# Kernel tuning notes

Hardware: AMD Instinct MI355X
Metric: run time of the kernel (lower is better)

## Reference

```python
import jax, jax.numpy as jnp
from jax import lax
import numpy as np

D_MODEL = 1024
BATCH = 2
SEQ = 8192
DEPTH = 1

D_MIX = D_MODEL
ROPE_THETA = 500000.0
Q_BLOCK = 128
NSA_HEADS = 8
NSA_KV_GROUPS = 2
NSA_HPG = NSA_HEADS // NSA_KV_GROUPS
NSA_HEAD_DIM = 64
NSA_ROPE_DIM = NSA_HEAD_DIM // 4
CMP_BLOCK = 32
CMP_STRIDE = 16
CMP_HIDDEN = 4 * NSA_HEAD_DIM
SLC_BLOCK = 64
SLC_TOPK = 16
WINDOW = 512
FORCE_SCORE = 1e9
MLA_HEADS = 8
MLA_NOPE_DIM = 64
MLA_ROPE_DIM = 32
MLA_V_DIM = 64
MLA_Q_RANK = 384
MLA_KV_RANK = 256
D_FF = 2816
ALPHA = (2.0 * DEPTH) ** 0.25
BETA = (8.0 * DEPTH) ** -0.25
N_MOD = 9
EPS = 1e-5

NSA_Q = NSA_HEADS * NSA_HEAD_DIM
NSA_KV = NSA_KV_GROUPS * NSA_HEAD_DIM
NSA_GATE = 3 * NSA_HEADS
IN_SIZES = [NSA_Q] + [NSA_KV] * 6 + [NSA_GATE, MLA_Q_RANK, MLA_KV_RANK, MLA_ROPE_DIM]
D_IN = sum(IN_SIZES)


def layer_norm(x, g, b):
    xf = x.astype(jnp.float32)
    mu = jnp.mean(xf, -1, keepdims=True)
    var = jnp.mean(jnp.square(xf - mu), -1, keepdims=True)
    return ((xf - mu) * lax.rsqrt(var + EPS) * g + b).astype(x.dtype)


def rms_norm(x, g):
    xf = x.astype(jnp.float32)
    return (xf * lax.rsqrt(jnp.mean(xf * xf, -1, keepdims=True) + EPS) * g).astype(x.dtype)


def rope(x, pos, dim):
    half = dim // 2
    inv = ROPE_THETA ** (-jnp.arange(half, dtype=jnp.float32) / half)
    ang = pos.astype(jnp.float32)[:, None] * inv[None, :]
    cos = jnp.cos(ang).astype(x.dtype)
    sin = jnp.sin(ang).astype(x.dtype)
    x1, x2, rest = x[..., :half], x[..., half:dim], x[..., dim:]
    return jnp.concatenate([x1 * cos - x2 * sin, x2 * cos + x1 * sin, rest], axis=-1)


def masked_softmax(s, mask):
    s = jnp.where(mask, s.astype(jnp.float32), -jnp.inf)
    m = jnp.max(s, -1, keepdims=True)
    m = jnp.where(jnp.isfinite(m), m, 0.0)
    e = jnp.where(mask, jnp.exp(s - m), 0.0)
    return e / jnp.maximum(jnp.sum(e, -1, keepdims=True), 1e-30)


def swiglu(u, wg, wu, wd):
    return (jax.nn.silu(u @ wg) * (u @ wu)) @ wd


def compress(kv, pos_emb, w1, w2):
    T = kv.shape[2]
    n_cmp = (T - CMP_BLOCK) // CMP_STRIDE + 1
    idx = np.arange(n_cmp)[:, None] * CMP_STRIDE + np.arange(CMP_BLOCK)[None, :]
    blocks = kv[:, :, idx] + pos_emb
    flat = blocks.reshape(blocks.shape[:3] + (CMP_BLOCK * NSA_HEAD_DIM,))
    return jax.nn.gelu(flat @ w1) @ w2


def gather_blocks(blocks, idx):
    return jax.vmap(jax.vmap(lambda kb, ix: kb[ix]))(blocks, idx)


def nsa_mixer(q, kc, vc, ks, vs, kw, vw, gate_logits, pos,
              cmp_k_pos, cmp_k_w1, cmp_k_w2, cmp_v_pos, cmp_v_w1, cmp_v_w2):
    B, T, _ = q.shape
    nb = T // Q_BLOCK
    scale = NSA_HEAD_DIM ** -0.5
    q = q.reshape(B, T, NSA_KV_GROUPS, NSA_HPG, NSA_HEAD_DIM).transpose(0, 2, 3, 1, 4)
    q = rope(q, pos, NSA_ROPE_DIM)
    gates = jax.nn.sigmoid(gate_logits.reshape(B, T, NSA_KV_GROUPS, NSA_HPG, 3).transpose(0, 2, 3, 1, 4))

    def kv_heads(a):
        return a.reshape(B, T, NSA_KV_GROUPS, NSA_HEAD_DIM).transpose(0, 2, 1, 3)

    kc, vc, ks, vs, kw, vw = [kv_heads(a) for a in (kc, vc, ks, vs, kw, vw)]
    kc, ks, kw = rope(kc, pos, NSA_ROPE_DIM), rope(ks, pos, NSA_ROPE_DIM), rope(kw, pos, NSA_ROPE_DIM)

    k_cmp = compress(kc, cmp_k_pos, cmp_k_w1, cmp_k_w2)
    v_cmp = compress(vc, cmp_v_pos, cmp_v_w1, cmp_v_w2)
    n_cmp = k_cmp.shape[2]
    cmp_start = np.arange(n_cmp) * CMP_STRIDE
    cmp_end = jnp.asarray(cmp_start + CMP_BLOCK - 1)
    n_slc = T // SLC_BLOCK
    n_sel = min(SLC_TOPK, n_slc)
    slc_start = np.arange(n_slc) * SLC_BLOCK
    overlap = jnp.asarray(((cmp_start[:, None] < slc_start[None, :] + SLC_BLOCK) &
                           (cmp_start[:, None] + CMP_BLOCK > slc_start[None, :])).astype(np.float32))
    ks_blk = ks.reshape(B, NSA_KV_GROUPS, n_slc, SLC_BLOCK, NSA_HEAD_DIM)
    vs_blk = vs.reshape(B, NSA_KV_GROUPS, n_slc, SLC_BLOCK, NSA_HEAD_DIM)
    pad = ((0, 0), (0, 0), (WINDOW, 0), (0, 0))
    kw_pad, vw_pad = jnp.pad(kw, pad), jnp.pad(vw, pad)
    jj = jnp.arange(n_slc)

    def block(args):
        i, qb, gb = args
        t = i * Q_BLOCK + jnp.arange(Q_BLOCK)
        s = jnp.einsum('bghqd,bgnd->bghqn', qb, k_cmp) * scale
        p_cmp = masked_softmax(s, cmp_end[None, :] <= t[:, None])
        o_cmp = jnp.einsum('bghqn,bgnd->bghqd', p_cmp.astype(v_cmp.dtype), v_cmp)
        imp = jnp.einsum('bghqn,nj->bgqj', p_cmp, overlap)
        cur = t // SLC_BLOCK
        causal_blk = (jj[None, :] * SLC_BLOCK) <= t[:, None]
        forced = (jj[None, :] == 0) | (jj[None, :] == cur[:, None]) | (jj[None, :] == cur[:, None] - 1)
        imp = jnp.where(forced & causal_blk, FORCE_SCORE, jnp.where(causal_blk, imp, -1.0))
        _, sel = lax.top_k(imp, n_sel)
        k_sel = gather_blocks(ks_blk, sel).reshape(B, NSA_KV_GROUPS, Q_BLOCK, n_sel * SLC_BLOCK, NSA_HEAD_DIM)
        v_sel = gather_blocks(vs_blk, sel).reshape(B, NSA_KV_GROUPS, Q_BLOCK, n_sel * SLC_BLOCK, NSA_HEAD_DIM)
        sel_pos = (sel[..., None] * SLC_BLOCK + jnp.arange(SLC_BLOCK)).reshape(B, NSA_KV_GROUPS, Q_BLOCK, n_sel * SLC_BLOCK)
        m_sel = (sel_pos <= t[None, None, :, None])[:, :, None]
        s = jnp.einsum('bghqd,bgqkd->bghqk', qb, k_sel) * scale
        p_sel = masked_softmax(s, m_sel)
        o_sel = jnp.einsum('bghqk,bgqkd->bghqd', p_sel.astype(v_sel.dtype), v_sel)
        kwb = lax.dynamic_slice_in_dim(kw_pad, i * Q_BLOCK, WINDOW + Q_BLOCK, axis=2)
        vwb = lax.dynamic_slice_in_dim(vw_pad, i * Q_BLOCK, WINDOW + Q_BLOCK, axis=2)
        s_pos = i * Q_BLOCK - WINDOW + jnp.arange(WINDOW + Q_BLOCK)
        diff = t[:, None] - s_pos[None, :]
        m_win = (s_pos[None, :] >= 0) & (diff >= 0) & (diff < WINDOW)
        s = jnp.einsum('bghqd,bgkd->bghqk', qb, kwb) * scale
        p_win = masked_softmax(s, m_win)
        o_win = jnp.einsum('bghqk,bgkd->bghqd', p_win.astype(vwb.dtype), vwb)
        gb = gb.astype(qb.dtype)
        return gb[..., 0:1] * o_cmp + gb[..., 1:2] * o_sel + gb[..., 2:3] * o_win

    qbs = jnp.moveaxis(q.reshape(B, NSA_KV_GROUPS, NSA_HPG, nb, Q_BLOCK, NSA_HEAD_DIM), 3, 0)
    gbs = jnp.moveaxis(gates.reshape(B, NSA_KV_GROUPS, NSA_HPG, nb, Q_BLOCK, 3), 3, 0)
    out = lax.map(block, (jnp.arange(nb), qbs, gbs))
    out = jnp.moveaxis(out, 0, 3).reshape(B, NSA_KV_GROUPS, NSA_HPG, T, NSA_HEAD_DIM)
    return out.transpose(0, 3, 1, 2, 4).reshape(B, T, NSA_HEADS * NSA_HEAD_DIM)


def mla_mixer(cq, ckv, k_rope, pos, q_norm_g, kv_norm_g, w_uq, w_ukv):
    B, T, _ = cq.shape
    nb = T // Q_BLOCK
    scale = (MLA_NOPE_DIM + MLA_ROPE_DIM) ** -0.5
    q = (rms_norm(cq, q_norm_g) @ w_uq).reshape(B, T, MLA_HEADS, MLA_NOPE_DIM + MLA_ROPE_DIM).transpose(0, 2, 1, 3)
    q_nope, q_rope = q[..., :MLA_NOPE_DIM], rope(q[..., MLA_NOPE_DIM:], pos, MLA_ROPE_DIM)
    kv = (rms_norm(ckv, kv_norm_g) @ w_ukv).reshape(B, T, MLA_HEADS, MLA_NOPE_DIM + MLA_V_DIM).transpose(0, 2, 1, 3)
    k_nope, v = kv[..., :MLA_NOPE_DIM], kv[..., MLA_NOPE_DIM:]
    k_rope = rope(k_rope, pos, MLA_ROPE_DIM)
    key_pos = jnp.arange(T)

    def block(args):
        i, qn, qr = args
        t = i * Q_BLOCK + jnp.arange(Q_BLOCK)
        s = (jnp.einsum('bhqd,bhkd->bhqk', qn, k_nope) + jnp.einsum('bhqd,bkd->bhqk', qr, k_rope)) * scale
        p = masked_softmax(s, key_pos[None, :] <= t[:, None])
        return jnp.einsum('bhqk,bhkd->bhqd', p.astype(v.dtype), v)

    qn_b = jnp.moveaxis(q_nope.reshape(B, MLA_HEADS, nb, Q_BLOCK, MLA_NOPE_DIM), 2, 0)
    qr_b = jnp.moveaxis(q_rope.reshape(B, MLA_HEADS, nb, Q_BLOCK, MLA_ROPE_DIM), 2, 0)
    out = lax.map(block, (jnp.arange(nb), qn_b, qr_b))
    out = jnp.moveaxis(out, 0, 2).reshape(B, MLA_HEADS, T, MLA_V_DIM)
    return out.transpose(0, 2, 1, 3).reshape(B, T, MLA_HEADS * MLA_V_DIM)


def setup_inputs(seed: int = 0) -> dict:
    key = jax.random.key(seed)
    ks = jax.random.split(key, 24)
    n = lambda k, shape, s: jax.random.normal(k, shape, jnp.float32) * s
    L = DEPTH
    return {
        "x": n(ks[0], (BATCH, SEQ, D_MODEL), 1.0),
        "c": n(ks[1], (BATCH, D_MODEL), 1.0),
        "w_ada": n(ks[2], (L, D_MODEL, N_MOD * D_MODEL), 0.25 * D_MODEL ** -0.5),
        "b_ada": n(ks[3], (L, N_MOD * D_MODEL), 0.01),
        "ln_g": 1.0 + n(ks[4], (L, 3, D_MODEL), 0.02),
        "ln_b": n(ks[5], (L, 3, D_MODEL), 0.02),
        "ffn1_wg": n(ks[6], (L, D_MODEL, D_FF), D_MODEL ** -0.5),
        "ffn1_wu": n(ks[7], (L, D_MODEL, D_FF), D_MODEL ** -0.5),
        "ffn1_wd": n(ks[8], (L, D_FF, D_MODEL), BETA * D_FF ** -0.5),
        "w_in": n(ks[9], (L, D_MODEL, D_IN), D_MODEL ** -0.5),
        "cmp_k_pos": n(ks[10], (L, CMP_BLOCK, NSA_HEAD_DIM), 0.02),
        "cmp_k_w1": n(ks[11], (L, CMP_BLOCK * NSA_HEAD_DIM, CMP_HIDDEN), (CMP_BLOCK * NSA_HEAD_DIM) ** -0.5),
        "cmp_k_w2": n(ks[12], (L, CMP_HIDDEN, NSA_HEAD_DIM), CMP_HIDDEN ** -0.5),
        "cmp_v_pos": n(ks[13], (L, CMP_BLOCK, NSA_HEAD_DIM), 0.02),
        "cmp_v_w1": n(ks[14], (L, CMP_BLOCK * NSA_HEAD_DIM, CMP_HIDDEN), (CMP_BLOCK * NSA_HEAD_DIM) ** -0.5),
        "cmp_v_w2": n(ks[15], (L, CMP_HIDDEN, NSA_HEAD_DIM), CMP_HIDDEN ** -0.5),
        "mla_q_norm": 1.0 + n(ks[16], (L, MLA_Q_RANK), 0.02),
        "mla_kv_norm": 1.0 + n(ks[17], (L, MLA_KV_RANK), 0.02),
        "mla_w_uq": n(ks[18], (L, MLA_Q_RANK, MLA_HEADS * (MLA_NOPE_DIM + MLA_ROPE_DIM)), MLA_Q_RANK ** -0.5),
        "mla_w_ukv": n(ks[19], (L, MLA_KV_RANK, MLA_HEADS * (MLA_NOPE_DIM + MLA_V_DIM)), MLA_KV_RANK ** -0.5),
        "w_out": n(ks[20], (L, D_MIX, D_MODEL), BETA * D_MIX ** -0.5),
# ... rest of the reference not shown
```

## Files before the change

### kernel.hip

```cpp
#include <hip/hip_runtime.h>
#include <hip/hip_cooperative_groups.h>
#include <cstdio>
#include <cstdint>
#include <cmath>
namespace cg = cooperative_groups;
namespace pg8 {
#define PG8_LAS __attribute__((address_space(3)))
typedef unsigned short bf16_t;
typedef short bf16x8 __attribute__((ext_vector_type(8)));
typedef float f32x4 __attribute__((ext_vector_type(4)));
typedef unsigned u32x4 __attribute__((ext_vector_type(4)));
constexpr int BM = 256, BK = 64, HALF = 128, HTB = HALF * BK * 2  , STAGE_BYTES = 8 * HTB, NXCD = 8, WGM = 8;

__host__ __device__ __forceinline__ int lds_byte(int r, int c) { const int st = (r >> 4) * 2 + (c >> 5), rr = r & 15, cc = c & 31, ob = rr * 64 + cc * 2; return st * 1024 + (ob ^ (((ob >> 9) & 1) << 5)); }
__host__ __device__ __forceinline__ void stage_rc(int b, int& R, int& C) { const int st = b / 1024, sb = b % 1024, swz = sb ^ (((sb >> 9) & 1) << 5); R = (st >> 1) * 16 + swz / 64; C = (st & 1) * 32 + (swz % 64) / 2; }
__host__ __device__ __forceinline__ int perm32(int rho) { const int n = rho >> 4, i = rho & 15; return 8 * (i >> 2) + 4 * n + (i & 3); }

struct Unit { int pm, pn; };
struct Gemm { const bf16_t* A; const bf16_t* Bt; int M, N, K; };

struct StaticOrder {
    int nM, nN, nwg, G, c;
    __host__ __device__ void init(int M, int N, int G_, int c_) { nM = M / BM; nN = N / BM; nwg = nM * nN; G = G_; c = c_; }
    __host__ __device__ bool next(int i, Unit& u) const {
// ... 202 lines not shown
__device__ __forceinline__ float bf2f(unsigned short h) { return __builtin_bit_cast(float, (unsigned)h << 16); }
__device__ __forceinline__ void rope_cs(int pos, double invrev, float& c, float& s) {
    double a = (double)pos * invrev; a -= __builtin_floor(a); const float f = (float)a;
    s = __builtin_amdgcn_sinf(f); c = __builtin_amdgcn_cosf(f);
}

namespace pg8 {
struct EpiSwiglu {
    static constexpr bool PERM = true, AFTER_DRAIN = false;
    bf16_t* O; int ldc;
    __device__ __forceinline__ void operator()(const f32x4 (&acc)[2][2][4][2], const Unit& u, int wr, int wc, int fr, int fq) const {
        const int row0 = u.pm * BM + wr * 64 + fr, col0 = u.pn * 128 + wc * 32 + 8 * fq;
#pragma unroll
        for (int ai = 0; ai < 2; ++ai)
#pragma unroll
            for (int m = 0; m < 4; ++m) {
                bf16_t* rowp = O + (size_t)(row0 + ai * HALF + m * 16) * ldc + col0;
                float h[8];
#pragma unroll
                for (int n = 0; n < 2; ++n)
#pragma unroll
                    for (int e = 0; e < 4; ++e) { const float g = acc[ai][0][m][n][e], up = acc[ai][1][m][n][e]; h[4 * n + e] = g * __builtin_amdgcn_rcpf(1.f + __expf(-g)) * up; }
                u32x4 w; w.x = cvt_pk_bf16(h[0], h[1]); w.y = cvt_pk_bf16(h[2], h[3]); w.z = cvt_pk_bf16(h[4], h[5]); w.w = cvt_pk_bf16(h[6], h[7]);
                *(u32x4*)rowp = w;
            }
    }
};
struct EpiResid {
    static constexpr bool PERM = false, AFTER_DRAIN = false;
    const float* xin; float* out; const float* gate; float coef;
    __device__ __forceinline__ void operator()(const f32x4 (&acc)[2][2][4][2], const Unit& u, int wr, int wc, int fr, int fq) const {
        const int row0 = u.pm * BM + wr * 64 + fr, col0 = u.pn * BM + wc * 32 + 4 * fq;
#pragma unroll
        for (int ai = 0; ai < 2; ++ai)
#pragma unroll
            for (int m = 0; m < 4; ++m) {
                const int row = row0 + ai * HALF + m * 16; const int b = row >> 13;
#pragma unroll
                for (int bj = 0; bj < 2; ++bj)
#pragma unroll
                    for (int n = 0; n < 2; ++n) {
                        const int col = col0 + bj * HALF + n * 16;
                        const f32x4 gv = *(const f32x4*)(gate + (size_t)b * 9216 + col);
                        const f32x4 xv = *(const f32x4*)(xin + (size_t)row * 1024 + col);
                        const f32x4 o = xv * ALPHA + (gv + 1.0f) * coef * acc[ai][bj][m][n];
                        *(f32x4*)(out + (size_t)row * 1024 + col) = o;
                    }
            }
    }
};
struct EpiF32 {
    static constexpr bool PERM = false, AFTER_DRAIN = false;
    float* out; int ldc;
    __device__ __forceinline__ void operator()(const f32x4 (&acc)[2][2][4][2], const Unit& u, int wr, int wc, int fr, int fq) const {
        const int row0 = u.pm * BM + wr * 64 + fr, col0 = u.pn * BM + wc * 32 + 4 * fq;
#pragma unroll
        for (int ai = 0; ai < 2; ++ai)
#pragma unroll
            for (int m = 0; m < 4; ++m)
#pragma unroll
                for (int bj = 0; bj < 2; ++bj)
#pragma unroll
                    for (int n = 0; n < 2; ++n) *(f32x4*)(out + (size_t)(row0 + ai * HALF + m * 16) * ldc + col0 + bj * HALF + n * 16) = acc[ai][bj][m][n];
    }
};
struct EpiQmla {
    static constexpr bool PERM = false, AFTER_DRAIN = false;
    bf16_t* O; const float* cst;
    __device__ __forceinline__ void operator()(const f32x4 (&acc)[2][2][4][2], const Unit& u, int wr, int wc, int fr, int fq) const {
        const int row0 = u.pm * BM + wr * 64 + fr, col0 = u.pn * BM + wc * 32 + 4 * fq;
        if (u.pn < 2) {
#pragma unroll
            for (int ai = 0; ai < 2; ++ai)
#pragma unroll
                for (int m = 0; m < 4; ++m)
#pragma unroll
                    for (int bj = 0; bj < 2; ++bj)
#pragma unroll
                        for (int n = 0; n < 2; ++n) { const f32x4 v = acc[ai][bj][m][n] * QS_MLA; unsigned lo = cvt_pk_bf16(v[0], v[1]), hi = cvt_pk_bf16(v[2], v[3]);
                            unsigned long long w = (unsigned long long)lo | ((unsigned long long)hi << 32);
                            *(unsigned long long*)(O + (size_t)(row0 + ai * HALF + m * 16) * 768 + col0 + bj * HALF + n * 16) = w; }
        } else {
#pragma unroll
            for (int ai = 0; ai < 2; ++ai)
#pragma unroll
                for (int m = 0; m < 4; ++m) {
                    const int row = row0 + ai * HALF + m * 16; const int pos = row & 8191;
                    const f32x4 cs = *(const f32x4*)(cst + (size_t)pos * 32 + 4 * fq), sn = *(const f32x4*)(cst + (size_t)pos * 32 + 16 + 4 * fq);
#pragma unroll
                    for (int bj = 0; bj < 2; ++bj) {
                        const f32x4 x1 = acc[ai][bj][m][0], x2 = acc[ai][bj][m][1];
                        const f32x4 o1 = (x1 * cs - x2 * sn) * QS_MLA, o2 = (x2 * cs + x1 * sn) * QS_MLA;
                        bf16_t* p = O + (size_t)row * 768 + col0 + bj * HALF;
                        *(unsigned long long*)(p) = (unsigned long long)cvt_pk_bf16(o1[0], o1[1]) | ((unsigned long long)cvt_pk_bf16(o1[2], o1[3]) << 32);
                        *(unsigned long long*)(p + 16) = (unsigned long long)cvt_pk_bf16(o2[0], o2[1]) | ((unsigned long long)cvt_pk_bf16(o2[2], o2[3]) << 32);
                    }
                }
        }
    }
};
}

namespace att {
constexpr int OFF_K = 0, OFF_V = 13312, BUFSZ = 22528, OFF_SEL = 2 * BUFSZ, OFF_IMP = OFF_SEL + 1024, OFF_OC = OFF_IMP + 64 * 132 * 4, OFF_END = OFF_OC + 8 * 512 * 16;
static_assert(OFF_END <= 147456 - 64 && OFF_OC % 16 == 0, "attention LDS map");
constexpr int VSTR = 72, ISTR = 132;
enum { CAUSAL = 0, WINDOW = 1, CMP = 2, SEL = 3 };
constexpr float NEG = -1e30f;

template <int DQK> struct Stage { v4u k0, k1, v; };

template <int DQK> __device__ __forceinline__ void stage_load(Stage<DQK>& s, const bf16* K0, int p0, const bf16* K1, int p1, const bf16* V, int pv, int tile, bool withV, int tid) {
    { const int key = tid >> 3, c = tid & 7; s.k0 = *(const v4u*)(K0 + (size_t)(64 * tile + key) * p0 + 8 * c); }
    if (DQK == 96) { if (tid < 256) { const int key = tid >> 2, c = tid & 3; s.k1 = *(const v4u*)(K1 + (size_t)(64 * tile + key) * p1 + 8 * c); } }
    if (withV) { const int w = tid >> 6, ky = tid & 63; s.v = *(const v4u*)(V + (size_t)(64 * tile + ky) * pv + 8 * w); }
}
template <int DQK> __device__ __forceinline__ void stage_store(const Stage<DQK>& s, LAS unsigned char* lds, bool withV, int tid) {
    constexpr int KSTR = DQK + 8;
    { const int key = tid >> 3, c = tid & 7; *(LAS v4u*)(lds + OFF_K + (key * KSTR + 8 * c) * 2) = s.k0; }
    if (DQK == 96) { if (tid < 256) { const int key = tid >> 2, c = tid & 3; *(LAS v4u*)(lds + OFF_K + (key * KSTR + 64 + 8 * c) * 2) = s.k1; } }
    if (withV) { const int w = tid >> 6, ky = tid & 63; LAS unsigned short* vt = (LAS unsigned short*)(lds + OFF_V);
#pragma unroll
        for (int e = 0; e < 8; ++e) vt[(8 * w + e) * VSTR + ky] = (unsigned short)((s.v[e >> 1] >> (16 * (e & 1))) & 0xffffu); }
}

template <int DQK> __device__ __forceinline__ void qk_tile(LAS unsigned char* lds, const bf16x8 (&qf)[DQK / 32], f32x4 (&s)[4], int fr, int fq) {
    constexpr int KSTR = DQK + 8, NKS = DQK / 32;
#pragma unroll
    for (int ss = 0; ss < 4; ++ss) {
        s[ss] = (f32x4){0.f, 0.f, 0.f, 0.f};
#pragma unroll
        for (int ks = 0; ks < NKS; ++ks) {
            const bf16x8 kf = *(const LAS bf16x8*)(lds + OFF_K + ((16 * ss + fr) * KSTR + 32 * ks + 8 * fq) * 2);
            s[ss] = __builtin_amdgcn_mfma_f32_16x16x32_bf16(kf, qf[ks], s[ss], 0, 0, 0);
        }
    }
}
template <int MODE> __device__ __forceinline__ bool key_ok(int kpos, int tpos, bool rowsel) {
    if (MODE == CAUSAL) return kpos <= tpos;
    if (MODE == WINDOW) return kpos <= tpos && kpos + 512 > tpos;
    if (MODE == CMP) return 16 * kpos + 31 <= tpos;
    return rowsel && kpos <= tpos;
}
typedef float f32x2_t __attribute__((ext_vector_type(2))); typedef __bf16 bf16x2_t __attribute__((ext_vector_type(2)));
__device__ __forceinline__ unsigned cvtpk(float lo, float hi) { f32x2_t v = {lo, hi}; bf16x2_t b = __builtin_convertvector(v, bf16x2_t); return __builtin_bit_cast(unsigned, b); }
__device__ __forceinline__ float rows_max(float v) {
    auto a = __builtin_amdgcn_permlane16_swap(__float_as_uint(v), __float_as_uint(v), false, false); v = fmaxf(__uint_as_float(a[0]), __uint_as_float(a[1]));
    auto c = __builtin_amdgcn_permlane32_swap(__float_as_uint(v), __float_as_uint(v), false, false); return fmaxf(__uint_as_float(c[0]), __uint_as_float(c[1]));
}
__device__ __forceinline__ float rows_sum(float v) {
    auto a = __builtin_amdgcn_permlane16_swap(__float_as_uint(v), __float_as_uint(v), false, false); v = __uint_as_float(a[0]) + __uint_as_float(a[1]);
    auto c = __builtin_amdgcn_permlane32_swap(__float_as_uint(v), __float_as_uint(v), false, false); return __uint_as_float(c[0]) + __uint_as_float(c[1]);
}
template <int DQK, int MODE, bool FULL> __device__ __forceinline__ void qt_tile(LAS unsigned char* lds, const bf16x8 (&qf)[DQK / 32], int kbase, int tpos, bool rowsel, float& m, float& l, f32x4 (&o)[4], int fr, int fq) {
    f32x4 s[4];
    qk_tile<DQK>(lds, qf, s, fr, fq);
    float mx;
    if (FULL) {
        mx = fmaxf(fmaxf(s[0][0], s[0][1]), fmaxf(s[0][2], s[0][3]));
#pragma unroll
        for (int ss = 1; ss < 4; ++ss) mx = fmaxf(mx, fmaxf(fmaxf(s[ss][0], s[ss][1]), fmaxf(s[ss][2], s[ss][3])));
    } else {
        mx = NEG;
#pragma unroll
        for (int ss = 0; ss < 4; ++ss)
#pragma unroll
            for (int i = 0; i < 4; ++i) { const bool ok = key_ok<MODE>(kbase + 16 * ss + 4 * fq + i, tpos, rowsel); const float v = ok ? s[ss][i] : NEG; s[ss][i] = v; mx = fmaxf(mx, v); }
    }
    mx = rows_max(mx);
    if (__any(mx > m ? 1 : 0)) {
        const float mnew = fmaxf(m, mx); const float alpha = __builtin_amdgcn_exp2f(m - mnew);
        l *= alpha; m = mnew;
#pragma unroll
        for (int dt = 0; dt < 4; ++dt) o[dt] = o[dt] * alpha;
    }
    float rs = 0.f;
#pragma unroll
    for (int ss = 0; ss < 4; ++ss)
#pragma unroll
        for (int i = 0; i < 4; ++i) { const float v = s[ss][i]; float p = __builtin_amdgcn_exp2f(v - m); if (!FULL && MODE != CAUSAL) p = (v > -1e29f) ? p : 0.f; s[ss][i] = p; rs += p; }
    l += rs;
    bf16x8 pb[2];
#pragma unroll
    for (int j = 0; j < 2; ++j) {
        const v4u w = (v4u){cvtpk(s[2 * j][0], s[2 * j][1]), cvtpk(s[2 * j][2], s[2 * j][3]), cvtpk(s[2 * j + 1][0], s[2 * j + 1][1]), cvtpk(s[2 * j + 1][2], s[2 * j + 1][3])};
        pb[j] = __builtin_bit_cast(bf16x8, w);
    }
#pragma unroll
    for (int dt = 0; dt < 4; ++dt)
#pragma unroll
        for (int j = 0; j < 2; ++j) {
            const LAS unsigned char* vp = lds + OFF_V + ((16 * dt + fr) * VSTR + 32 * j + 4 * fq) * 2;
            const v2u lo = *(const LAS v2u*)vp, hi = *(const LAS v2u*)(vp + 32);
            const v4u w = (v4u){lo.x, lo.y, hi.x, hi.y};
            o[dt] = __builtin_amdgcn_mfma_f32_16x16x32_bf16(__builtin_bit_cast(bf16x8, w), pb[j], o[dt], 0, 0, 0);
        }
}

template <int DQK, int MODE> __device__ __forceinline__ void attn_pass(LAS unsigned char* lds, const bf16* K0, int p0, const bf16* K1, int p1, const bf16* V, int pv, int tlo, int thi,
        const bf16x8 (&qf)[2][DQK / 32], const int (&tpos)[2], const int (&tok)[2], int wave_tmin, int wave_tmax, f32x4 (&o)[2][4], float (&mfin)[2], float (&linv)[2], int tid, int fr, int fq) {
    asm volatile("" : "+v"(tid)); asm volatile("" : "+s"(K0), "+s"(V)); if (DQK == 96) asm volatile("" : "+s"(K1));
    fr = tid & 15; fq = (tid & 63) >> 4;
    float m[2] = {NEG, NEG}, l[2] = {0.f, 0.f};
#pragma unroll
    for (int i = 0; i < 2; ++i)
#pragma unroll
        for (int dt = 0; dt < 4; ++dt) o[i][dt] = (f32x4){0.f, 0.f, 0.f, 0.f};
    Stage<DQK> st;
    stage_load<DQK>(st, K0, p0, K1, p1, V, pv, tlo, true, tid);
    stage_store<DQK>(st, lds, true, tid);
    __syncthreads();
    for (int t = tlo; t <= thi; ++t) {
        LAS unsigned char* buf = lds + ((t - tlo) & 1) * BUFSZ;
        if (t < thi) stage_load<DQK>(st, K0, p0, K1, p1, V, pv, t + 1, true, tid);
        const int kbase = 64 * t;
        const bool skip = (MODE == CMP) ? (16 * kbase + 31 > wave_tmax) : (kbase > wave_tmax);
        if (!skip) {
            bool full = (MODE == CMP) ? (16 * (kbase + 63) + 31 <= wave_tmin) : (kbase + 63 <= wave_tmin);
            if (MODE == WINDOW) full = full && (kbase + 512 > wave_tmax);
#pragma unroll
            for (int i = 0; i < 2; ++i) {
                bool rowsel = true; bool fl = full;
                if (MODE == SEL) { const unsigned w = ((const LAS unsigned*)(lds + OFF_SEL))[tok[i] * 4 + (t >> 5)]; rowsel = ((w >> (t & 31)) & 1u) != 0u; if (!__any(rowsel ? 1 : 0)) continue; fl = full && __all(rowsel ? 1 : 0); }
                if (fl) qt_tile<DQK, MODE, true>(buf, qf[i], kbase, tpos[i], rowsel, m[i], l[i], o[i], fr, fq);
                else qt_tile<DQK, MODE, false>(buf, qf[i], kbase, tpos[i], rowsel, m[i], l[i], o[i], fr, fq);
            }
        }
        if (t < thi) stage_store<DQK>(st, lds + (((t - tlo) & 1) ^ 1) * BUFSZ, true, tid);
        __syncthreads();
    }
#pragma unroll
    for (int i = 0; i < 2; ++i) {
        const float lt = rows_sum(l[i]);
        const float iv = lt > 0.f ? 1.0f / lt : 0.f;
        mfin[i] = m[i]; linv[i] = iv;
#pragma unroll
        for (int dt = 0; dt < 4; ++dt) o[i][dt] = o[i][dt] * iv;
    }
}

struct NsaPtrs { const bf16 *QN, *KV6, *KCMP, *VCMP; const float* GATES; bf16* OCAT; };

__device__ __forceinline__ void nsa_load_q(const bf16* QN, int b, int g, int tid, int t0, bf16x8 (&qf)[2][2]) {
    asm volatile("" : "+v"(tid)); asm volatile("" : "+s"(QN));
    const int wave = tid >> 6, fr = tid & 15, fq = (tid & 63) >> 4, hh = fr >> 2;
#pragma unroll
    for (int i = 0; i < 2; ++i) {
        const size_t mrow = (size_t)b * T + t0 + 8 * wave + 4 * i + (fr & 3);
        const bf16* qrow = QN + mrow * 512 + (g * 4 + hh) * 64;
#pragma unroll
        for (int ks = 0; ks < 2; ++ks) qf[i][ks] = *(const bf16x8*)(qrow + 32 * ks + 8 * fq);
    }
}
__device__ __forceinline__ void nsa_item(LAS unsigned char* lds, const NsaPtrs& P, int b, int g, int qb, int tid) {
    const int wave = tid >> 6, lane = tid & 63, fr = lane & 15, fq = lane >> 4, hh = fr >> 2;
    const int t0 = 64 * qb; const size_t bg = (size_t)(b * 2 + g);
    int tpos[2], tok[2];
#pragma unroll
    for (int i = 0; i < 2; ++i) { tok[i] = 8 * wave + 4 * i + (fr & 3); tpos[i] = t0 + tok[i]; }
    const int wave_tmin = t0 + 8 * wave, wave_tmax = t0 + 8 * wave + 7;
    LAS float* imp = (LAS float*)(lds + OFF_IMP);
    LAS f32x4* ocl = (LAS f32x4*)(lds + OFF_OC);
    for (int idx = tid; idx < 64 * ISTR; idx += NTHREADS) imp[idx] = 0.f;
    bf16x8 qf[2][2]; f32x4 o[2][4]; float mf[2], li[2];
    const bf16* Kc = P.KCMP + bg * 512 * 64; const bf16* Vc = P.VCMP + bg * 512 * 64;
    const int thi_c = ((t0 + 63 - 31) >> 4) >> 6;
    nsa_load_q(P.QN, b, g, tid, t0, qf);
    attn_pass<64, CMP>(lds, Kc, 64, nullptr, 0, Vc, 64, 0, thi_c, qf, tpos, tok, wave_tmin, wave_tmax, o, mf, li, tid, fr, fq);
#pragma unroll
    for (int i = 0; i < 2; ++i) { const float gc = P.GATES[((size_t)b * T + tpos[i]) * 24 + g * 12 + hh * 3 + 0];
#pragma unroll
        for (int dt = 0; dt < 4; ++dt) ocl[(i * 4 + dt) * NTHREADS + tid] = o[i][dt] * gc; }
#ifndef NSA_NO_IMP
    int tid_i = tid; asm volatile("" : "+v"(tid_i)); const int fr_i = tid_i & 15, fq_i = (tid_i & 63) >> 4; asm volatile("" : "+s"(Kc));
    for (int t = 0; t <= thi_c; ++t) {
        __syncthreads();
        { const int key = tid_i >> 3, c = tid_i & 7; *(LAS v4u*)(lds + OFF_K + (key * 72 + 8 * c) * 2) = *(const v4u*)(Kc + (size_t)(64 * t + key) * 64 + 8 * c); }
        __syncthreads();
        if (16 * (64 * t) + 31 > wave_tmax) continue;
#pragma unroll
        for (int i = 0; i < 2; ++i) {
            f32x4 s[4];
            qk_tile<64>(lds, qf[i], s, fr_i, fq_i);
#pragma unroll
            for (int ss = 0; ss < 4; ++ss) {
                float a = 0.f, b3 = 0.f;
#pragma unroll
                for (int e = 0; e < 4; ++e) { const int n = 64 * t + 16 * ss + 4 * fq_i + e; const float p = (16 * n + 31 <= tpos[i]) ? __builtin_amdgcn_exp2f(s[ss][e] - mf[i]) * li[i] : 0.f; a += p; if (e == 3) b3 = p; }
                a += __shfl_xor(a, 4); a += __shfl_xor(a, 8); b3 += __shfl_xor(b3, 4); b3 += __shfl_xor(b3, 8);
                if (fr_i < 4) { const int jp = 16 * t + 4 * ss + fq_i;
                    __hip_atomic_fetch_add(imp + tok[i] * ISTR + jp, a, __ATOMIC_RELAXED, __HIP_MEMORY_SCOPE_WORKGROUP);
                    __hip_atomic_fetch_add(imp + tok[i] * ISTR + jp + 1, b3, __ATOMIC_RELAXED, __HIP_MEMORY_SCOPE_WORKGROUP); }
            }
        }
    }
#endif
    __syncthreads();
#ifndef NSA_NO_TOPK
    {
        int tid_k = tid; asm volatile("" : "+v"(tid_k)); const int tk = tid_k >> 3, part = tid_k & 7;
        float v[16]; int cnt[16];
#pragma unroll
        for (int jj = 0; jj < 16; ++jj) { const int j = part * 16 + jj; const bool causal = j <= qb, forced = (j == 0) || (j == qb) || (j == qb - 1);
            const float val = !causal ? -1.0f : (forced ? 1e9f : imp[tk * ISTR + j]); v[jj] = val; cnt[jj] = 0; }
        __syncthreads();
#pragma unroll
        for (int jj = 0; jj < 16; ++jj) imp[tk * ISTR + part * 16 + jj] = v[jj];
        __syncthreads();
        for (int k = 0; k <= qb; ++k) { const float vk = imp[tk * ISTR + k];
#pragma unroll
            for (int jj = 0; jj < 16; ++jj) { const int j = part * 16 + jj; cnt[jj] += ((vk > v[jj]) || (vk == v[jj] && k < j)) ? 1 : 0; } }
        unsigned bits = 0u;
#pragma unroll
        for (int jj = 0; jj < 16; ++jj) { const int j = part * 16 + jj; if (j <= qb && cnt[jj] < 16) bits |= (1u << jj); }
        ((LAS unsigned short*)(lds + OFF_SEL))[tk * 8 + part] = (unsigned short)bits;
    }
#endif
    __syncthreads();
#ifndef NSA_NO_SEL
    nsa_load_q(P.QN, b, g, tid, t0, qf);
    attn_pass<64, SEL>(lds, P.KV6 + 2 * KV6_SEG + bg * T * 64, 64, nullptr, 0, P.KV6 + 3 * KV6_SEG + bg * T * 64, 64, 0, qb, qf, tpos, tok, wave_tmin, wave_tmax, o, mf, li, tid, fr, fq);
#pragma unroll
    for (int i = 0; i < 2; ++i) { const float gs = P.GATES[((size_t)b * T + tpos[i]) * 24 + g * 12 + hh * 3 + 1];
#pragma unroll
        for (int dt = 0; dt < 4; ++dt) ocl[(i * 4 + dt) * NTHREADS + tid] += o[i][dt] * gs; }
#endif
    nsa_load_q(P.QN, b, g, tid, t0, qf);
    attn_pass<64, WINDOW>(lds, P.KV6 + 4 * KV6_SEG + bg * T * 64, 64, nullptr, 0, P.KV6 + 5 * KV6_SEG + bg * T * 64, 64, (qb >= 8 ? qb - 8 : 0), qb, qf, tpos, tok, wave_tmin, wave_tmax, o, mf, li, tid, fr, fq);
#pragma unroll
    for (int i = 0; i < 2; ++i) {
        const float gw = P.GATES[((size_t)b * T + tpos[i]) * 24 + g * 12 + hh * 3 + 2];
        bf16* orow = P.OCAT + ((size_t)b * T + tpos[i]) * 1024 + (g * 4 + hh) * 64 + 4 * fq;
#pragma unroll
        for (int dt = 0; dt < 4; ++dt) { const f32x4 r = ocl[(i * 4 + dt) * NTHREADS + tid] + o[i][dt] * gw;
            *(unsigned long long*)(orow + 16 * dt) = (unsigned long long)pk2(r[0], r[1]) | ((unsigned long long)pk2(r[2], r[3]) << 32); }
    }
}

struct MlaPtrs { const bf16 *QMLA, *KVMLA, *KR; bf16* OCAT; };
__device__ __forceinline__ void mla_item(LAS unsigned char* lds, const MlaPtrs& P, int b, int h, int qb, int tid) {
    const int wave = tid >> 6, lane = tid & 63, fr = lane & 15, fq = lane >> 4;
    const int t0 = 256 * qb;
    int tpos[2], tok[2]; bf16x8 qf[2][3];
#pragma unroll
    for (int i = 0; i < 2; ++i) {
        tok[i] = 0; tpos[i] = t0 + 32 * wave + 16 * i + fr;
        const bf16* qrow = P.QMLA + ((size_t)b * T + tpos[i]) * 768;
        qf[i][0] = *(const bf16x8*)(qrow + h * 64 + 8 * fq); qf[i][1] = *(const bf16x8*)(qrow + h * 64 + 32 + 8 * fq); qf[i][2] = *(const bf16x8*)(qrow + 512 + h * 32 + 8 * fq);
    }
    const int wave_tmin = t0 + 32 * wave, wave_tmax = t0 + 32 * wave + 31;
    f32x4 o[2][4]; float mf[2], li[2];
    const bf16* kv = P.KVMLA + (size_t)b * T * 1024;
    attn_pass<96, CAUSAL>(lds, kv + h * 64, 1024, P.KR + (size_t)b * T * 32, 32, kv + 512 + h * 64, 1024, 0, 4 * qb + 3, qf, tpos, tok, wave_tmin, wave_tmax, o, mf, li, tid, fr, fq);
#pragma unroll
    for (int i = 0; i < 2; ++i) {
        bf16* orow = P.OCAT + ((size_t)b * T + tpos[i]) * 1024 + 512 + h * 64 + 4 * fq;
#pragma unroll
        for (int dt = 0; dt < 4; ++dt) { const f32x4 r = o[i][dt];
            *(unsigned long long*)(orow + 16 * dt) = (unsigned long long)pk2(r[0], r[1]) | ((unsigned long long)pk2(r[2], r[3]) << 32); }
    }
}
}

__device__ __forceinline__ void tr_item(const float* W, int N, int k0, int n0, bf16* WT, int Kd, int drow0, int dk0, LAS float* scr, int lane) {
#pragma unroll 8
    for (int i = 0; i < 32; ++i) { const int kk = 2 * i + (lane >> 5); const int n = n0 + (lane & 31); scr[kk * 33 + (lane & 31)] = (n < N) ? W[(size_t)(k0 + kk) * N + n] : 0.f; }
    LDS_WAIT();
    const int c = lane & 7;
#pragma unroll
    for (int j = 0; j < 4; ++j) { const int n = (lane >> 3) + 8 * j; const LAS float* s = scr + (8 * c) * 33 + n;
        v4u o; o.x = pk2(s[0 * 33], s[1 * 33]); o.y = pk2(s[2 * 33], s[3 * 33]); o.z = pk2(s[4 * 33], s[5 * 33]); o.w = pk2(s[6 * 33], s[7 * 33]);
        *(v4u*)(WT + (size_t)(drow0 + n) * Kd + dk0 + 8 * c) = o; }
    LDS_WAIT();
}

template <bool DO_LN, bool DO_U> __device__ __forceinline__ void row_pass(const float* xin, float* xout, const float* lng, const float* lnb, const float* mod, int sh_off, int sc_off, bf16* U, int gw, int NGW, int lane) {
    for (int m = gw; m < M; m += NGW) {
        const int b = m >> 13;
        const f32x4* xr = (const f32x4*)(xin + (size_t)m * D) + lane;
// ... 437 lines not shown
```

Measured before the change: 1.903 ms.

## Process both query sub-tiles per K tile and fold max subtraction into MFMA init

The attention inner tile now handles both 16-row query fragments together. Each K fragment loaded from LDS is reused for two MFMAs, and each V fragment load feeds both PV MFMAs. The running max is subtracted by seeding the QK accumulator with -m, so the exp no longer needs a separate subtract, and rescaling only happens when the tile's max is positive. Masked entries now rely on exp2 of a large negative value underflowing to zero rather than an explicit select. The cost is higher register pressure, and there is some numerical risk in the lazy-max update.

```diff
diff --git a/kernel.hip b/kernel.hip
--- a/kernel.hip
+++ b/kernel.hip
@@ -378,39 +378,59 @@
     auto a = __builtin_amdgcn_permlane16_swap(__float_as_uint(v), __float_as_uint(v), false, false); v = __uint_as_float(a[0]) + __uint_as_float(a[1]);
     auto c = __builtin_amdgcn_permlane32_swap(__float_as_uint(v), __float_as_uint(v), false, false); return __uint_as_float(c[0]) + __uint_as_float(c[1]);
 }
-template <int DQK, int MODE, bool FULL> __device__ __forceinline__ void qt_tile(LAS unsigned char* lds, const bf16x8 (&qf)[DQK / 32], int kbase, int tpos, bool rowsel, float& m, float& l, f32x4 (&o)[4], int fr, int fq) {
-    f32x4 s[4];
-    qk_tile<DQK>(lds, qf, s, fr, fq);
-    float mx;
-    if (FULL) {
-        mx = fmaxf(fmaxf(s[0][0], s[0][1]), fmaxf(s[0][2], s[0][3]));
-#pragma unroll
-        for (int ss = 1; ss < 4; ++ss) mx = fmaxf(mx, fmaxf(fmaxf(s[ss][0], s[ss][1]), fmaxf(s[ss][2], s[ss][3])));
-    } else {
-        mx = NEG;
+template <int DQK, int MODE, bool FULL, int I0, int NQ> __device__ __forceinline__ void tile_n(LAS unsigned char* lds, const bf16x8 (&qf)[2][DQK / 32], int kbase, const int (&tpos)[2], const bool (&rowsel)[2],
+        float (&m)[2], float (&l)[2], f32x4 (&o)[2][4], int fr, int fq) {
+    constexpr int KSTR = DQK + 8, NKS = DQK / 32;
+    f32x4 s[NQ][4]; float meff[NQ];
+#pragma unroll
+    for (int q = 0; q < NQ; ++q) { meff[q] = (m[I0 + q] > -1e29f) ? m[I0 + q] : 0.f; const float c = -meff[q];
+#pragma unroll
+        for (int ss = 0; ss < 4; ++ss) s[q][ss] = (f32x4){c, c, c, c}; }
+#pragma unroll
+    for (int ss = 0; ss < 4; ++ss)
+#pragma unroll
+        for (int ks = 0; ks < NKS; ++ks) {
+            const bf16x8 kf = *(const LAS bf16x8*)(lds + OFF_K + ((16 * ss + fr) * KSTR + 32 * ks + 8 * fq) * 2);
+#pragma unroll
+            for (int q = 0; q < NQ; ++q) s[q][ss] = __builtin_amdgcn_mfma_f32_16x16x32_bf16(kf, qf[I0 + q][ks], s[q][ss], 0, 0, 0);
+        }
+    bf16x8 pb[NQ][2];
+#pragma unroll
+    for (int q = 0; q < NQ; ++q) {
+        float mx;
+        if (FULL) {
+            mx = fmaxf(fmaxf(s[q][0][0], s[q][0][1]), fmaxf(s[q][0][2], s[q][0][3]));
+#pragma unroll
+            for (int ss = 1; ss < 4; ++ss) mx = fmaxf(mx, fmaxf(fmaxf(s[q][ss][0], s[q][ss][1]), fmaxf(s[q][ss][2], s[q][ss][3])));
+        } else {
+            mx = NEG;
+#pragma unroll
+            for (int ss = 0; ss < 4; ++ss)
+#pragma unroll
+                for (int i = 0; i < 4; ++i) { const bool ok = key_ok<MODE>(kbase + 16 * ss + 4 * fq + i, tpos[I0 + q], rowsel[I0 + q]); const float v = ok ? s[q][ss][i] : NEG; s[q][ss][i] = v; mx = fmaxf(mx, v); }
+        }
+        mx = rows_max(mx);
+        const float mo = m[I0 + q];
+        const bool need = (mo > -1e29f) ? (mx > 0.f) : (mx > -1e29f);
+        if (__any(need ? 1 : 0)) {
+            const float delta = need ? mx : 0.f; const float mnew = need ? meff[q] + delta : mo; const float alpha = need ? __builtin_amdgcn_exp2f(mo - mnew) : 1.0f;
+            l[I0 + q] *= alpha; m[I0 + q] = mnew;
+#pragma unroll
+            for (int dt = 0; dt < 4; ++dt) o[I0 + q][dt] = o[I0 + q][dt] * alpha;
+#pragma unroll
+            for (int ss = 0; ss < 4; ++ss) s[q][ss] = s[q][ss] - delta;
+        }
+        float rs = 0.f;
 #pragma unroll
         for (int ss = 0; ss < 4; ++ss)
 #pragma unroll
-            for (int i = 0; i < 4; ++i) { const bool ok = key_ok<MODE>(kbase + 16 * ss + 4 * fq + i, tpos, rowsel); const float v = ok ? s[ss][i] : NEG; s[ss][i] = v; mx = fmaxf(mx, v); }
-    }
-    mx = rows_max(mx);
-    if (__any(mx > m ? 1 : 0)) {
-        const float mnew = fmaxf(m, mx); const float alpha = __builtin_amdgcn_exp2f(m - mnew);
-        l *= alpha; m = mnew;
-#pragma unroll
-        for (int dt = 0; dt < 4; ++dt) o[dt] = o[dt] * alpha;
-    }
-    float rs = 0.f;
-#pragma unroll
-    for (int ss = 0; ss < 4; ++ss)
-#pragma unroll
-        for (int i = 0; i < 4; ++i) { const float v = s[ss][i]; float p = __builtin_amdgcn_exp2f(v - m); if (!FULL && MODE != CAUSAL) p = (v > -1e29f) ? p : 0.f; s[ss][i] = p; rs += p; }
-    l += rs;
-    bf16x8 pb[2];
-#pragma unroll
-    for (int j = 0; j < 2; ++j) {
-        const v4u w = (v4u){cvtpk(s[2 * j][0], s[2 * j][1]), cvtpk(s[2 * j][2], s[2 * j][3]), cvtpk(s[2 * j + 1][0], s[2 * j + 1][1]), cvtpk(s[2 * j + 1][2], s[2 * j + 1][3])};
-        pb[j] = __builtin_bit_cast(bf16x8, w);
+            for (int i = 0; i < 4; ++i) { const float pe = __builtin_amdgcn_exp2f(s[q][ss][i]); s[q][ss][i] = pe; rs += pe; }
+        l[I0 + q] += rs;
+#pragma unroll
+        for (int j = 0; j < 2; ++j) {
+            const v4u w = (v4u){cvtpk(s[q][2 * j][0], s[q][2 * j][1]), cvtpk(s[q][2 * j][2], s[q][2 * j][3]), cvtpk(s[q][2 * j + 1][0], s[q][2 * j + 1][1]), cvtpk(s[q][2 * j + 1][2], s[q][2 * j + 1][3])};
+            pb[q][j] = __builtin_bit_cast(bf16x8, w);
+        }
     }
 #pragma unroll
     for (int dt = 0; dt < 4; ++dt)
@@ -419,7 +439,8 @@
             const LAS unsigned char* vp = lds + OFF_V + ((16 * dt + fr) * VSTR + 32 * j + 4 * fq) * 2;
             const v2u lo = *(const LAS v2u*)vp, hi = *(const LAS v2u*)(vp + 32);
             const v4u w = (v4u){lo.x, lo.y, hi.x, hi.y};
-            o[dt] = __builtin_amdgcn_mfma_f32_16x16x32_bf16(__builtin_bit_cast(bf16x8, w), pb[j], o[dt], 0, 0, 0);
+#pragma unroll
+            for (int q = 0; q < NQ; ++q) o[I0 + q][dt] = __builtin_amdgcn_mfma_f32_16x16x32_bf16(__builtin_bit_cast(bf16x8, w), pb[q][j], o[I0 + q][dt], 0, 0, 0);
         }
 }
 
@@ -444,13 +465,15 @@
         if (!skip) {
             bool full = (MODE == CMP) ? (16 * (kbase + 63) + 31 <= wave_tmin) : (kbase + 63 <= wave_tmin);
             if (MODE == WINDOW) full = full && (kbase + 512 > wave_tmax);
-#pragma unroll
-            for (int i = 0; i < 2; ++i) {
-                bool rowsel = true; bool fl = full;
-                if (MODE == SEL) { const unsigned w = ((const LAS unsigned*)(lds + OFF_SEL))[tok[i] * 4 + (t >> 5)]; rowsel = ((w >> (t & 31)) & 1u) != 0u; if (!__any(rowsel ? 1 : 0)) continue; fl = full && __all(rowsel ? 1 : 0); }
-                if (fl) qt_tile<DQK, MODE, true>(buf, qf[i], kbase, tpos[i], rowsel, m[i], l[i], o[i], fr, fq);
-                else qt_tile<DQK, MODE, false>(buf, qf[i], kbase, tpos[i], rowsel, m[i], l[i], o[i], fr, fq);
-            }
+            bool rowsel[2] = {true, true}; bool n0 = true, n1 = true;
+            if (MODE == SEL) {
+#pragma unroll
+                for (int i = 0; i < 2; ++i) { const unsigned w = ((const LAS unsigned*)(lds + OFF_SEL))[tok[i] * 4 + (t >> 5)]; rowsel[i] = ((w >> (t & 31)) & 1u) != 0u; }
+                n0 = __any(rowsel[0] ? 1 : 0) != 0; n1 = __any(rowsel[1] ? 1 : 0) != 0;
+                full = full && (__all((rowsel[0] && rowsel[1]) ? 1 : 0) != 0);
+            }
+            if (n0 && n1) { if (full) tile_n<DQK, MODE, true, 0, 2>(buf, qf, kbase, tpos, rowsel, m, l, o, fr, fq); else tile_n<DQK, MODE, false, 0, 2>(buf, qf, kbase, tpos, rowsel, m, l, o, fr, fq); }
+            else if (MODE == SEL) { if (n0) tile_n<DQK, MODE, false, 0, 1>(buf, qf, kbase, tpos, rowsel, m, l, o, fr, fq); else if (n1) tile_n<DQK, MODE, false, 1, 1>(buf, qf, kbase, tpos, rowsel, m, l, o, fr, fq); }
         }
         if (t < thi) stage_store<DQK>(st, lds + (((t - tlo) & 1) ^ 1) * BUFSZ, true, tid);
         __syncthreads();
```

Result: faster. 1.798 ms (-5.5%).
